# Kernel tuning notes

Measured on AMD Instinct MI355X. Metric: run time of the kernel, lower is better.

## Reference

```python
"""Hybrid autoregressive decoder layer with parallel head groups (Hymba-style).

One pre-norm layer. The token-mixing width D_MIX = D_MODEL is split into two head
groups that read the same RMS-normalised input through ONE combined input
projection: a chunked gated linear attention (GLA) group with a low-rank
data-dependent decay, and a MoBA block-sparse softmax attention group with
partial rotary positions. Their per-group outputs are concatenated and mixed by ONE
output projection. Then a pre-norm cross-attention into 256 memory tokens, a
pre-norm squared-ReLU MLP, and one final RMSNorm.

Inputs:  x (BATCH, SEQ, D_MODEL), mem (BATCH, N_MEM, D_MODEL), per-layer weights
         stacked on a leading DEPTH axis, final norm gain (D_MODEL,).
Output:  (BATCH, SEQ, D_MODEL)
"""
import jax
import jax.numpy as jnp
from jax import lax
import numpy as np

D_MODEL = 4096
BATCH = 4
SEQ = 4096
DEPTH = 1

EPS = 1e-6
N_MEM = 256
D_MIX = D_MODEL
GLA_HEADS = 8
GLA_DV = D_MIX // 2
GLA_DK = GLA_DV // 2
GLA_HEAD_V = GLA_DV // GLA_HEADS
GLA_GATE_RANK = 16
GLA_GATE_NORM = 16.0
GLA_CHUNK = 64
MOBA_WIDTH = D_MIX - GLA_DV
MOBA_HEAD_DIM = 128
MOBA_HEADS = MOBA_WIDTH // MOBA_HEAD_DIM
MOBA_BLOCK = 256
MOBA_TOPK = 3
MOBA_QCHUNK = 16
ROPE_THETA = 500000.0
ROPE_DIM = MOBA_HEAD_DIM // 4
CROSS_HEADS = 4
CROSS_HEAD_DIM = D_MODEL // CROSS_HEADS
D_FF = 4 * D_MODEL
IN_SIZES = (GLA_DK, GLA_DK, GLA_DV, GLA_GATE_RANK, GLA_DV, MOBA_WIDTH, MOBA_WIDTH, MOBA_WIDTH)
IN_WIDTH = 2 * GLA_DK + 2 * GLA_DV + GLA_GATE_RANK + 3 * MOBA_WIDTH


def rms_norm(x, g):
    xf = x.astype(jnp.float32)
    y = xf * lax.rsqrt(jnp.mean(xf * xf, axis=-1, keepdims=True) + EPS)
    return (y * g.astype(jnp.float32)).astype(x.dtype)


def partial_rotary(x, pos):
    half = ROPE_DIM // 2
    inv_freq = ROPE_THETA ** (-jnp.arange(0, ROPE_DIM, 2, dtype=jnp.float32) / ROPE_DIM)
    ang = pos.astype(jnp.float32)[:, None] * inv_freq[None, :]
    cos, sin = jnp.cos(ang), jnp.sin(ang)
    x1, x2, xp = x[..., :half], x[..., half:ROPE_DIM], x[..., ROPE_DIM:]
    rot = jnp.concatenate([x1 * cos - x2 * sin, x1 * sin + x2 * cos], axis=-1)
    return jnp.concatenate([rot.astype(x.dtype), xp], axis=-1)


def gla_chunked(q, k, v, g):
    B, H, S, dk = q.shape
    dv = v.shape[-1]
    C = GLA_CHUNK
    N = S // C
    f32 = jnp.float32
    out_dtype = v.dtype
    q = q.astype(f32) * (dk ** -0.5)
    k, v, g = k.astype(f32), v.astype(f32), g.astype(f32)
    q, k, g = (t.reshape(B, H, N, C, dk) for t in (q, k, g))
    v = v.reshape(B, H, N, C, dv)
    b = jnp.cumsum(g, axis=3)
    b_last = b[:, :, :, -1:, :]
    q_dec = q * jnp.exp(b)
    k_inv = k * jnp.exp(-b)
    k_end = k * jnp.exp(b_last - b)
    causal = jnp.tril(jnp.ones((C, C), dtype=bool))
    A = jnp.where(causal, jnp.einsum('bhnck,bhnsk->bhncs', q_dec, k_inv), 0.0)
    o_intra = jnp.einsum('bhncs,bhnsv->bhncv', A, v)
    dS = jnp.einsum('bhnsk,bhnsv->bhnkv', k_end, v)
    decay = jnp.exp(b_last[:, :, :, 0, :])

    def step(state, inp):
        d, ds = inp
        return state * d[..., None] + ds, state

    s0 = jnp.zeros((B, H, dk, dv), f32)
    _, s_before = lax.scan(step, s0, (jnp.moveaxis(decay, 2, 0), jnp.moveaxis(dS, 2, 0)))
    s_before = jnp.moveaxis(s_before, 0, 2)
    o_inter = jnp.einsum('bhnck,bhnkv->bhncv', q_dec, s_before)
    return (o_intra + o_inter).reshape(B, H, S, dv).astype(out_dtype)


def moba_attention(q, k, v):
    B, H, S, dh = q.shape
    L = MOBA_BLOCK
    NB = -(-S // L)
    pad = NB * L - S
    f32 = jnp.float32
    kp = jnp.pad(k, ((0, 0), (0, 0), (0, pad), (0, 0)))
    vp = jnp.pad(v, ((0, 0), (0, 0), (0, pad), (0, 0)))
    kb = kp.reshape(B, H, NB, L, dh)
    vb = vp.reshape(B, H, NB, L, dh)
    k_mean = jnp.mean(kb.astype(f32), axis=3)
    pos = jnp.arange(S)
    q_blk = pos // L
    gate = jnp.einsum('bhsd,bhnd->bhsn', q.astype(f32), k_mean)
    past = jnp.arange(NB)[None, :] < q_blk[:, None]
    gate = jnp.where(past, gate, -jnp.inf)
    topk = min(MOBA_TOPK, NB)
    _, sel = lax.top_k(gate, topk)
    sel_valid = sel < q_blk[:, None]

    QC = MOBA_QCHUNK
    NQ = S // QC
    qc = jnp.moveaxis(q.reshape(B, H, NQ, QC, dh), 2, 0)
    selc = jnp.moveaxis(sel.reshape(B, H, NQ, QC, topk), 2, 0)
    validc = jnp.moveaxis(sel_valid.reshape(B, H, NQ, QC, topk), 2, 0)
    starts = jnp.arange(NQ) * QC
    b_ix = jnp.arange(B)[:, None, None, None]
    h_ix = jnp.arange(H)[None, :, None, None]
    scale = dh ** -0.5

    def one_chunk(args):
        qq, ss, vv, start = args
        blk = start // L
        k_own = lax.dynamic_index_in_dim(kb, blk, axis=2, keepdims=False)
        v_own = lax.dynamic_index_in_dim(vb, blk, axis=2, keepdims=False)
        q_pos = start + jnp.arange(QC)
        k_pos = blk * L + jnp.arange(L)
        s_own = jnp.einsum('bhqd,bhkd->bhqk', qq, k_own).astype(f32) * scale
        s_own = jnp.where(k_pos[None, :] <= q_pos[:, None], s_own, -jnp.inf)
        k_sel = kb[b_ix, h_ix, ss]
        v_sel = vb[b_ix, h_ix, ss]
        s_sel = jnp.einsum('bhqd,bhqjkd->bhqjk', qq, k_sel).astype(f32) * scale
        s_sel = jnp.where(vv[..., None], s_sel, -jnp.inf).reshape(B, H, QC, topk * L)
        p = jax.nn.softmax(jnp.concatenate([s_own, s_sel], axis=-1), axis=-1)
        p_own = p[..., :L].astype(v.dtype)
        p_sel = p[..., L:].reshape(B, H, QC, topk, L).astype(v.dtype)
        return (jnp.einsum('bhqk,bhkd->bhqd', p_own, v_own)
                + jnp.einsum('bhqjk,bhqjkd->bhqd', p_sel, v_sel))

    o = lax.map(one_chunk, (qc, selc, validc, starts))
    return jnp.moveaxis(o, 0, 2).reshape(B, H, S, dh)


def hybrid_mixer(xn, w_in, w_gate_up, b_gate, gla_norm_g, w_out):
    B, S, _ = xn.shape
    proj = xn @ w_in
    gq, gk, gv, g_low, g_out, mq, mk, mv = jnp.split(
        proj, np.cumsum(IN_SIZES)[:-1].tolist(), axis=-1)

    def heads(t, n):
        return t.reshape(B, S, n, -1).transpose(0, 2, 1, 3)

    g_log = jax.nn.log_sigmoid((g_low @ w_gate_up + b_gate).astype(jnp.float32)) / GLA_GATE_NORM
    o_gla = gla_chunked(heads(gq, GLA_HEADS), heads(gk, GLA_HEADS),
                        heads(gv, GLA_HEADS), heads(g_log, GLA_HEADS))
    o_gla = rms_norm(o_gla.transpose(0, 2, 1, 3), gla_norm_g)
    o_gla = (o_gla * jax.nn.silu(g_out.reshape(B, S, GLA_HEADS, GLA_HEAD_V))).reshape(B, S, GLA_DV)

    pos = jnp.arange(S)
    q = partial_rotary(heads(mq, MOBA_HEADS), pos)
    k = partial_rotary(heads(mk, MOBA_HEADS), pos)
    o_moba = moba_attention(q, k, heads(mv, MOBA_HEADS))
    o_moba = o_moba.transpose(0, 2, 1, 3).reshape(B, S, MOBA_WIDTH)

    return jnp.concatenate([o_gla, o_moba], axis=-1) @ w_out


def cross_attention(hn, mem_n, w_cq, w_ck, w_cv, w_co):
    B, S, D = hn.shape
    M = mem_n.shape[1]
    q = (hn @ w_cq).reshape(B, S, CROSS_HEADS, CROSS_HEAD_DIM)
    k = (mem_n @ w_ck).reshape(B, M, CROSS_HEADS, CROSS_HEAD_DIM)
    v = (mem_n @ w_cv).reshape(B, M, CROSS_HEADS, CROSS_HEAD_DIM)
    s = jnp.einsum('bshd,bmhd->bhsm', q, k).astype(jnp.float32) * (CROSS_HEAD_DIM ** -0.5)
    p = jax.nn.softmax(s, axis=-1).astype(v.dtype)
    o = jnp.einsum('bhsm,bmhd->bshd', p, v).reshape(B, S, D)
    return o @ w_co


def squared_relu_mlp(hn, w_up, w_down):
    return jnp.square(jax.nn.relu(hn @ w_up)) @ w_down


def setup_inputs(seed: int = 0) -> dict:
    key = jax.random.key(seed)
    ks = jax.random.split(key, 20)
    f32 = jnp.float32

    def w(k, shape, fan_in):
        return jax.random.normal(k, shape, f32) * (fan_in ** -0.5)

    def gain(k, shape):
        return 1.0 + 0.02 * jax.random.normal(k, shape, f32)

    L = DEPTH
    return {
        'x': jax.random.normal(ks[0], (BATCH, SEQ, D_MODEL), f32),
        'mem': jax.random.normal(ks[1], (BATCH, N_MEM, D_MODEL), f32),
        'norm_mix_g': gain(ks[2], (L, D_MODEL)),
        'w_in': w(ks[3], (L, D_MODEL, IN_WIDTH), D_MODEL),
        'w_gate_up': w(ks[4], (L, GLA_GATE_RANK, GLA_DK), GLA_GATE_RANK),
        'b_gate': 0.1 * jax.random.normal(ks[5], (L, GLA_DK), f32),
        'gla_norm_g': gain(ks[6], (L, GLA_HEAD_V)),
        'w_out': w(ks[7], (L, D_MIX, D_MODEL), D_MIX),
        'norm_cross_g': gain(ks[8], (L, D_MODEL)),
        'norm_mem_g': gain(ks[9], (L, D_MODEL)),
        'w_cq': w(ks[10], (L, D_MODEL, D_MODEL), D_MODEL),
        'w_ck': w(ks[11], (L, D_MODEL, D_MODEL), D_MODEL),
        'w_cv': w(ks[12], (L, D_MODEL, D_MODEL), D_MODEL),
        'w_co': w(ks[13], (L, D_MODEL, D_MODEL), D_MODEL),
        'norm_mlp_g': gain(ks[14], (L, D_MODEL)),
        'w_up': w(ks[15], (L, D_MODEL, D_FF), D_MODEL),
        'w_down': w(ks[16], (L, D_FF, D_MODEL), D_FF),
        'norm_final_g': gain(ks[17], (D_MODEL,)),
    }


def reference(x, mem, norm_mix_g, w_in, w_gate_up, b_gate, gla_norm_g, w_out,
              norm_cross_g, norm_mem_g, w_cq, w_ck, w_cv, w_co,
              norm_mlp_g, w_up, w_down, norm_final_g):
    h = x
    for l in range(DEPTH):
        h = h + hybrid_mixer(rms_norm(h, norm_mix_g[l]), w_in[l], w_gate_up[l],
                             b_gate[l], gla_norm_g[l], w_out[l])
        h = h + cross_attention(rms_norm(h, norm_cross_g[l]), rms_norm(mem, norm_mem_g[l]),
                                w_cq[l], w_ck[l], w_cv[l], w_co[l])
        h = h + squared_relu_mlp(rms_norm(h, norm_mlp_g[l]), w_up[l], w_down[l])
    return rms_norm(h, norm_final_g)
```

## Files before the change

### kernel.hip

```cpp
#include <hip/hip_runtime.h>
#include <cstdio>
#include <cstdint>

#ifndef PROBE_DUP
#define PROBE_DUP 0
#define PROBE_DUP_N 1
#endif
#ifndef MK_ONE_LAUNCH
#define MK_ONE_LAUNCH 1
#endif

constexpr int BATCH = 4, SEQ = 4096, DM = 4096, T = BATCH * SEQ;
constexpr int NMEM = 256, TM = BATCH * NMEM;
constexpr int INW = 12304, IN_N = 12288, PROJ_LD = 6144;
constexpr int C_GQ = 0, C_GK = 1024, C_GV = 2048, C_GOUT = 4096;
constexpr size_t QKVH_T = (size_t)BATCH * 16 * SEQ * 128;
constexpr int DFF = 16384, U_LD = DFF + 64;
constexpr float EPS = 1e-6f;
constexpr int RQ_LD = DFF + 128;
constexpr int IN_Q0 = 6144;

constexpr size_t MiB = 1u << 20;
constexpr size_t WS_CTL = 0, CTL_ZERO_BYTES = 32768;
constexpr size_t WS_RSTDX = 1 * MiB, WS_RSTD1 = WS_RSTDX + 65536, WS_RSTD2 = WS_RSTD1 + 65536;
// ... 4 lines not shown
constexpr size_t WS_UQ = 8 * MiB, WS_WDQ = 268 * MiB;
constexpr size_t WS_PROJ = WS_BIG, WS_QKVH = WS_BIG + 192 * MiB, WS_OMIX = WS_BIG + 384 * MiB, WS_P = WS_BIG, WS_U = WS_BIG;

#define GAS __attribute__((address_space(1)))
#define LAS __attribute__((address_space(3)))
typedef unsigned short bf16_t;
typedef short bf16x8 __attribute__((ext_vector_type(8)));
typedef short s16x4 __attribute__((ext_vector_type(4)));
typedef float f32x2 __attribute__((ext_vector_type(2)));
typedef float f32x4 __attribute__((ext_vector_type(4)));
typedef float f32x16 __attribute__((ext_vector_type(16)));
typedef unsigned u32x2 __attribute__((ext_vector_type(2)));
typedef unsigned u32x4 __attribute__((ext_vector_type(4)));
typedef int i32x4 __attribute__((ext_vector_type(4)));

typedef _Float16 h16x2 __attribute__((ext_vector_type(2)));
typedef _Float16 h16x8 __attribute__((ext_vector_type(8)));
__device__ __forceinline__ unsigned cvt_pk_bf16(float lo, float hi) { unsigned r; asm volatile("v_cvt_pk_f16_f32 %0, %1, %2" : "=v"(r) : "v"(lo), "v"(hi)); return r; }
__device__ __forceinline__ float bf2f(unsigned short b) { return (float)__builtin_bit_cast(_Float16, b); }
__device__ __forceinline__ float bflo(unsigned w) { return (float)__builtin_bit_cast(h16x2, w)[0]; }
__device__ __forceinline__ float bfhi(unsigned w) { return (float)__builtin_bit_cast(h16x2, w)[1]; }
__device__ __forceinline__ f32x4 mfma16_h(bf16x8 a, bf16x8 b, f32x4 c) { return __builtin_amdgcn_mfma_f32_16x16x32_f16(__builtin_bit_cast(h16x8, a), __builtin_bit_cast(h16x8, b), c, 0, 0, 0); }
__device__ __forceinline__ f32x16 mfma32_h(bf16x8 a, bf16x8 b, f32x16 c) { return __builtin_amdgcn_mfma_f32_32x32x16_f16(__builtin_bit_cast(h16x8, a), __builtin_bit_cast(h16x8, b), c, 0, 0, 0); }

namespace pg8 {
constexpr int BM = 256, BK = 64, HALF = 128, HTB = HALF * BK * 2, STAGE_BYTES = 8 * HTB, NXCD = 8, WGM = 8;
__host__ __device__ __forceinline__ int lds_byte(int r, int c) { const int st = (r >> 4) * 2 + (c >> 5), rr = r & 15, cc = c & 31, ob = rr * 64 + cc * 2; return st * 1024 + (ob ^ (((ob >> 9) & 1) << 5)); }
__host__ __device__ __forceinline__ void stage_rc(int b, int& R, int& C) { const int st = b / 1024, sb = b % 1024, swz = sb ^ (((sb >> 9) & 1) << 5); R = (st >> 1) * 16 + swz / 64; C = (st & 1) * 32 + (swz % 64) / 2; }
__host__ __device__ __forceinline__ int perm32(int rho) { const int n = rho >> 4, i = rho & 15; return 8 * (i >> 2) + 4 * n + (i & 3); }
struct Unit { int pm, pn; };

struct StaticOrder {
    int nM, nN, nwg, G, c;
    __device__ void init(int M, int N, int G_, int c_) { nM = M / BM; nN = N / BM; nwg = nM * nN; G = G_; c = c_; }
    __device__ __forceinline__ bool next(int i, Unit& u) const {
        const long L = (long)i * G + c; if (L >= nwg) return false;
        int wgid = (int)L; { const int q = nwg / NXCD, r = nwg % NXCD, xcd = wgid % NXCD, off = wgid / NXCD; wgid = (xcd < r ? xcd * (q + 1) : r * (q + 1) + (xcd - r) * q) + off; }
        const int nig = WGM * nN, gid = wgid / nig, fm = gid * WGM, gsz = (nM - fm) < WGM ? (nM - fm) : WGM;
// ... 20 lines not shown
#pragma unroll
    for (int i = 0; i < 2; ++i) { int R, C; stage_rc(tid * 16 + i * 8192, R, C); const int Rb = Epi::PERM ? ((R & ~31) + perm32(R & 31)) : R;
        voffA[i] = (unsigned)(R * P.lda + C) * 2u; voffB[i] = (unsigned)(Rb * P.ldb + C) * 2u; }
    const size_t kstep = (size_t)(BK * 2);
    const size_t hstepA = (size_t)HALF * P.lda * 2, hstepB = (size_t)HALF * P.ldb * 2;
    const unsigned ldsw = (unsigned)wid * 1024u;
    const int aoff = lds_byte(wr * 64 + fr, fq * 8), boff = lds_byte(wc * 32 + fr, fq * 8);
#define PG8_SA(b, h) (((b) * 2 + (h)) * HTB)
#define PG8_SB(b, h) ((4 + (b) * 2 + (h)) * HTB)
#define PG8_STAGE(bufoff, gbase, voff) do { _Pragma("unroll") for (int _i = 0; _i < 2; ++_i) \
        __builtin_amdgcn_global_load_lds((const unsigned*)((const char*)(gbase) + (voff)[_i]), (LAS unsigned*)(lds + (bufoff) + ldsw + _i * 8192), 16, 0, 0); } while (0)
#define PG8_LDA(dst, b, h) do { _Pragma("unroll") for (int m = 0; m < 4; ++m) _Pragma("unroll") for (int k = 0; k < 2; ++k) dst[m][k] = *(const LAS bf16x8*)(lds + PG8_SA(b, h) + aoff + m * 2048 + k * 1024); } while (0)
#define PG8_LDB(dst, b, h) do { _Pragma("unroll") for (int n = 0; n < 2; ++n) _Pragma("unroll") for (int k = 0; k < 2; ++k) dst[n][k] = *(const LAS bf16x8*)(lds + PG8_SB(b, h) + boff + n * 2048 + k * 1024); } while (0)
#define PG8_MMA(ai, bj, At, Bt) do { __builtin_amdgcn_s_setprio(1); _Pragma("unroll") for (int m = 0; m < 4; ++m) _Pragma("unroll") for (int n = 0; n < 2; ++n) _Pragma("unroll") for (int k = 0; k < 2; ++k) { \
        if constexpr (I8) acc[ai][bj][m][n] = __builtin_amdgcn_mfma_i32_16x16x64_i8(__builtin_bit_cast(i32x4, Bt[n][k]), __builtin_bit_cast(i32x4, At[m][k]), acc[ai][bj][m][n], 0, 0, 0); \
        else acc[ai][bj][m][n] = mfma16_h(Bt[n][k], At[m][k], acc[ai][bj][m][n]); } __builtin_amdgcn_s_setprio(0); } while (0)
#define PG8_WAIT_V(n) asm volatile("s_waitcnt vmcnt(" #n ")" ::: "memory")
#define PG8_WAIT_L(n) asm volatile("s_waitcnt lgkmcnt(" #n ")" ::: "memory")
#define PG8_BAR __builtin_amdgcn_s_barrier()
#define PG8_SCHED __builtin_amdgcn_sched_barrier(0)
    Unit cur, nxt; int ui = 0;
    if (!S.next(0, cur)) return;
    typedef typename AccT<I8>::type acc_t;
    acc_t acc[2][2][4][2];
#pragma unroll
    for (int a = 0; a < 2; ++a)
#pragma unroll
        for (int b = 0; b < 2; ++b)
#pragma unroll
            for (int m = 0; m < 4; ++m)
#pragma unroll
// ... 66 lines not shown
        for (int ai = 0; ai < 2; ++ai)
#pragma unroll
            for (int m = 0; m < 4; ++m) { const int row = row0 + ai * HALF + m * 16; const float rs = rsv[ai][m]; bf16_t* rowp = O + (size_t)row * ldc + col0;
#pragma unroll
                for (int bj = 0; bj < 2; ++bj) { f32x4 v0 = acc[ai][bj][m][0] * rs, v1 = acc[ai][bj][m][1] * rs;
                    if (ACT == 1) {
#pragma unroll
                        for (int j = 0; j < 4; ++j) { const float a = fmaxf(v0[j], 0.f), b = fmaxf(v1[j], 0.f); v0[j] = a * a; v1[j] = b * b; } }
                    u32x4 w; w.x = cvt_pk_bf16(v0[0], v0[1]); w.y = cvt_pk_bf16(v0[2], v0[3]); w.z = cvt_pk_bf16(v1[0], v1[1]); w.w = cvt_pk_bf16(v1[2], v1[3]);
                    *(u32x4*)(rowp + bj * HALF) = w; } }
    }
};
struct EpiProjMoba {
    static constexpr bool PERM = true, AFTER_DRAIN = false;
    bf16_t* O; bf16_t* QH; const float* rowq; const float* cscale; const float* ropec; const float* ropes; int pn0;
    __device__ __forceinline__ void operator()(const i32x4 (&acc)[2][2][4][2], const Unit& u, int wr, int wc, int fr, int fq) const {
        const int row0 = u.pm * BM + wr * 64 + fr, col0 = u.pn * BM + wc * 32 + 8 * fq, pa = u.pn + pn0;
        f32x4 cs[2][2];
#pragma unroll
        for (int bj = 0; bj < 2; ++bj) { cs[bj][0] = *(const f32x4*)(cscale + col0 + bj * HALF); cs[bj][1] = *(const f32x4*)(cscale + col0 + bj * HALF + 4); }
        const bool hm = pa >= 24, rope = hm && (pa < 40) && (wc == 0);
        const int t3 = (pa - 24) >> 3, hp = (pa - 24) & 7;
        float rsv[2][4];
#pragma unroll
        for (int ai = 0; ai < 2; ++ai)
#pragma unroll
            for (int m = 0; m < 4; ++m) rsv[ai][m] = rowq[row0 + ai * HALF + m * 16];
        f32x4 nc0 = {1.f, 1.f, 1.f, 1.f}, nc1 = nc0, ns0 = {0.f, 0.f, 0.f, 0.f}, ns1 = ns0;
        if (rope) { const int pos = row0 & (SEQ - 1); const float* cp = ropec + pos * 16 + 8 * (fq & 1); const float* sp = ropes + pos * 16 + 8 * (fq & 1);
            nc0 = *(const f32x4*)cp; nc1 = *(const f32x4*)(cp + 4); ns0 = *(const f32x4*)sp; ns1 = *(const f32x4*)(sp + 4); }
#pragma unroll
        for (int ai = 0; ai < 2; ++ai)
#pragma unroll
            for (int m = 0; m < 4; ++m) { const int row = row0 + ai * HALF + m * 16; const float rs = rsv[ai][m];
                bf16_t* rowp = hm ? QH + (size_t)t3 * QKVH_T + ((size_t)((row >> 12) * 16 + 2 * hp) * SEQ + (row & (SEQ - 1))) * 128 + wc * 32 + 8 * fq : O + (size_t)row * PROJ_LD + pa * BM + wc * 32 + 8 * fq;
                const size_t bjstep = hm ? (size_t)SEQ * 128 : (size_t)HALF;
                f32x4 c0 = nc0, c1 = nc1, s0 = ns0, s1 = ns1;
                if (rope) {
                    if (ai * 4 + m < 7) { const int g1 = ai * 4 + m + 1, pos = (row0 + (g1 >> 2) * HALF + (g1 & 3) * 16) & (SEQ - 1); const float* cp = ropec + pos * 16 + 8 * (fq & 1); const float* sp = ropes + pos * 16 + 8 * (fq & 1);
                        nc0 = *(const f32x4*)cp; nc1 = *(const f32x4*)(cp + 4); ns0 = *(const f32x4*)sp; ns1 = *(const f32x4*)(sp + 4); }
                    if (fq < 2) { s0 = -s0; s1 = -s1; } }
#pragma unroll
                for (int bj = 0; bj < 2; ++bj) { const i32x4 a0 = acc[ai][bj][m][0], a1 = acc[ai][bj][m][1];
                    f32x4 v0 = (f32x4){(float)a0[0], (float)a0[1], (float)a0[2], (float)a0[3]} * cs[bj][0] * rs, v1 = (f32x4){(float)a1[0], (float)a1[1], (float)a1[2], (float)a1[3]} * cs[bj][1] * rs;
                    if (rope) { f32x4 p0, p1;
#pragma unroll
                        for (int j = 0; j < 4; ++j) { p0[j] = __shfl_xor(v0[j], 32); p1[j] = __shfl_xor(v1[j], 32); }
                        v0 = v0 * c0 + p0 * s0; v1 = v1 * c1 + p1 * s1; }
                    u32x4 w; w.x = cvt_pk_bf16(v0[0], v0[1]); w.y = cvt_pk_bf16(v0[2], v0[3]); w.z = cvt_pk_bf16(v1[0], v1[1]); w.w = cvt_pk_bf16(v1[2], v1[3]);
                    *(u32x4*)(rowp + bj * bjstep) = w; } }
    }
};
struct EpiUpI8 {
    static constexpr bool PERM = true, AFTER_DRAIN = false;
    bf16_t* O; int ldc; const float* rowq; const float* cscale;
    __device__ __forceinline__ void operator()(const i32x4 (&acc)[2][2][4][2], const Unit& u, int wr, int wc, int fr, int fq) const {
        const int row0 = u.pm * BM + wr * 64 + fr, col0 = u.pn * BM + wc * 32 + 8 * fq;
        f32x4 cs[2][2];
#pragma unroll
        for (int bj = 0; bj < 2; ++bj) { cs[bj][0] = *(const f32x4*)(cscale + col0 + bj * HALF); cs[bj][1] = *(const f32x4*)(cscale + col0 + bj * HALF + 4); }
        float rsv[2][4];
#pragma unroll
        for (int ai = 0; ai < 2; ++ai)
#pragma unroll
            for (int m = 0; m < 4; ++m) rsv[ai][m] = rowq[row0 + ai * HALF + m * 16];
// ... 204 lines not shown
        auto r0 = __builtin_amdgcn_permlane32_swap(a0, b0, false, false); auto r1 = __builtin_amdgcn_permlane32_swap(a1, b1, false, false); \
        u32x4 w = {r0[0], r1[0], r0[1], r1[1]}; OUT = *reinterpret_cast<bf16x8*>(&w); } while (0)
    PK4(p0, 0, pa0); PK4(p0, 8, pa1); PK4(p1, 0, pa2); PK4(p1, 8, pa3);
#undef PK4
}
template <int KB>
__device__ __forceinline__ void qkt(f32x16& p0, f32x16& p1, const char* K_lds, int r32, int hi, const bf16x8* qr) {
    p0 = f32x16{}; p1 = f32x16{};
    const char* kb[4];
#pragma unroll
    for (int dd = 0; dd < 4; ++dd) kb[dd] = K_lds + KB * SHM_K + KSWZ(r32, (dd * 16 + hi * 8) * 2);
#pragma unroll
    for (int d0 = 0; d0 < 8; ++d0) { const char* a = kb[d0 & 3] + (d0 >> 2) * 128;
        bf16x8 b0 = *reinterpret_cast<const bf16x8*>(a);
        bf16x8 b1 = *reinterpret_cast<const bf16x8*>(a + 32 * 256);
        p0 = mfma32_h(b0, qr[d0], p0);
        p1 = mfma32_h(b1, qr[d0], p1); }
}
template <int VB>
__device__ __forceinline__ void pv_tile(f32x16* o, int vb0, bf16x8 pa0, bf16x8 pa1, bf16x8 pa2, bf16x8 pa3) {
#define TRRD(dst, off) asm volatile("ds_read_b64_tr_b16 %0, %1 offset:%2" : "=&v"(dst) : "v"(vb0), "i"(off) : "memory")
#define PV_D0(d0) do { s16x4 l0, l1, l2, l3, h0, h1, h2, h3; constexpr int b_ = VB * SHM_V + v_rd_off(d0, 0, 0); \
        TRRD(l0, b_); TRRD(h0, b_ + 2048); TRRD(l1, b_ + 4096); TRRD(h1, b_ + 6144); TRRD(l2, b_ + 8192); TRRD(h2, b_ + 10240); TRRD(l3, b_ + 12288); TRRD(h3, b_ + 14336); \
        asm volatile("s_waitcnt lgkmcnt(0)" ::: "memory"); SBAR();   \
        o[d0] = mfma32_h(pa0, (bf16x8){l0[0], l0[1], l0[2], l0[3], h0[0], h0[1], h0[2], h0[3]}, o[d0]);   \
        o[d0] = mfma32_h(pa1, (bf16x8){l1[0], l1[1], l1[2], l1[3], h1[0], h1[1], h1[2], h1[3]}, o[d0]);   \
        o[d0] = mfma32_h(pa2, (bf16x8){l2[0], l2[1], l2[2], l2[3], h2[0], h2[1], h2[2], h2[3]}, o[d0]);   \
        o[d0] = mfma32_h(pa3, (bf16x8){l3[0], l3[1], l3[2], l3[3], h3[0], h3[1], h3[2], h3[3]}, o[d0]); } while (0)
    PV_D0(0); PV_D0(1); PV_D0(2); PV_D0(3);
#undef PV_D0
#undef TRRD
}
struct BlockRef { const bf16_t* Q; const bf16_t* K; const bf16_t* V; bf16_t* O; const float* km; int qb; };
struct Seam { bf16x8 qr[8]; bf16x8 st_v0, st_v1, st_k0, st_k1; };
#define ROWU(p, k0, half) ((const bf16_t*)((const char*)(p) + (size_t)((k0) + (half) * 32) * (LDQ * 2) + lane_ld))
#define VMW() asm volatile("s_waitcnt vmcnt(0)" ::: "memory")
#define VMWN(n) asm volatile("s_waitcnt vmcnt(%0)" :: "i"(n) : "memory")
#define SLOAD_H(Kp, Vp, k0) do { S.st_v0 = load8(ROWU(Vp, k0, 0)); S.st_v1 = load8(ROWU(Vp, k0, 1));              \
                         S.st_k0 = load8(ROWU(Kp, k0, 0)); S.st_k1 = load8(ROWU(Kp, k0, 1)); } while (0)
#define SWRITE_HK(bf) do { *(bf16x8*)(K_lds + (bf) * SHM_K + kws) = S.st_k0; *(bf16x8*)(K_lds + (bf) * SHM_K + kws + 32 * 256) = S.st_k1; } while (0)
#define SWRITE_HV(bf) do { *(bf16x8*)(V_lds + (bf) * SHM_V + vst0) = S.st_v0; *(bf16x8*)(V_lds + (bf) * SHM_V + vst1) = S.st_v1; } while (0)
#define SWRITE_H(bf) do { SWRITE_HV(bf); SWRITE_HK(bf); } while (0)
__device__ __forceinline__ void moba_prime(const BlockRef& cur, char* lds, Seam& S) {
// ... 189 lines not shown
        *(u32x4*)qp = qa; *(u32x4*)(qp + 8) = qb; *(u32x4*)kp = ka; *(u32x4*)(kp + 8) = kb;
        *(LAS u32x4*)(lds + GA_KI + mb::v_st(t, c0)) = ka; *(LAS u32x4*)(lds + GA_KI + mb::v_st(t, c0 + 8)) = kb;
    }
    __syncthreads();
    const int r = lane & 31, hh = lane >> 5;
    const int kbase = (int)(uintptr_t)(lds + GA_KI) + mb::v_rd_base(lane), vbase = (int)(uintptr_t)(lds + GA_VT + (wave >> 2) * 16384) + mb::v_rd_base(lane);
    bf16x8 vf[4];
    switch (wave & 3) {
        case 0: GLA_FRAG(vf[0], vbase, 0, 0); GLA_FRAG(vf[1], vbase, 0, 1); GLA_FRAG(vf[2], vbase, 0, 2); GLA_FRAG(vf[3], vbase, 0, 3); break;
        case 1: GLA_FRAG(vf[0], vbase, 1, 0); GLA_FRAG(vf[1], vbase, 1, 1); GLA_FRAG(vf[2], vbase, 1, 2); GLA_FRAG(vf[3], vbase, 1, 3); break;
        case 2: GLA_FRAG(vf[0], vbase, 2, 0); GLA_FRAG(vf[1], vbase, 2, 1); GLA_FRAG(vf[2], vbase, 2, 2); GLA_FRAG(vf[3], vbase, 2, 3); break;
        default: GLA_FRAG(vf[0], vbase, 3, 0); GLA_FRAG(vf[1], vbase, 3, 1); GLA_FRAG(vf[2], vbase, 3, 2); GLA_FRAG(vf[3], vbase, 3, 3); break;
    }
    bf16_t* ob = dSt + ((size_t)unit * 256 + 32 * wave + r) * 128 + 8 * hh;
#define GA_KB(kb_) do { f32x16 acc = {}; bf16x8 kf; \
        GLA_FRAG(kf, kbase, kb_, 0); acc = mfma32_h(kf, vf[0], acc); GLA_FRAG(kf, kbase, kb_, 1); acc = mfma32_h(kf, vf[1], acc); \
        GLA_FRAG(kf, kbase, kb_, 2); acc = mfma32_h(kf, vf[2], acc); GLA_FRAG(kf, kbase, kb_, 3); acc = mfma32_h(kf, vf[3], acc); \
          \
        u32x2 w[4]; \
        _Pragma("unroll") for (int g4 = 0; g4 < 4; ++g4) { const f32x4 dk = *(const LAS f32x4*)(lds + L_BT + ((kb_) * 32 + 8 * g4 + 4 * hh) * 4); \
            w[g4].x = cvt_pk_bf16(acc[4 * g4] * dk[0], acc[4 * g4 + 1] * dk[1]); w[g4].y = cvt_pk_bf16(acc[4 * g4 + 2] * dk[2], acc[4 * g4 + 3] * dk[3]); } \
        _Pragma("unroll") for (int p = 0; p < 2; ++p) { auto rx = __builtin_amdgcn_permlane32_swap(w[2 * p].x, w[2 * p + 1].x, false, false); auto ry = __builtin_amdgcn_permlane32_swap(w[2 * p].y, w[2 * p + 1].y, false, false); \
            u32x4 o4 = {rx[0], ry[0], rx[1], ry[1]}; *(u32x4*)(ob + (kb_) * 32 + 16 * p) = o4; } } while (0)
    GA_KB(0); GA_KB(1); GA_KB(2); GA_KB(3);
#undef GA_KB
    __syncthreads();
}
__device__ __forceinline__ void gc_unit(LAS unsigned char* lds, int unit, const bf16_t* proj, const bf16_t* dSt, const float* gnorm, bf16_t* omix, int tid, int wave, int lane) {
    const int n = unit & 63, bh = unit >> 6, b = bh >> 3, h = bh & 7;
    const size_t row0 = (size_t)b * SEQ + n * 64;
    bf16x8 sfr[8];
    { const bf16_t* sp = dSt + ((size_t)unit * 256 + 32 * wave + (lane & 31)) * 128 + (lane >> 5) * 8;
#pragma unroll
      for (int ks = 0; ks < 8; ++ks) sfr[ks] = *(const bf16x8*)(sp + ks * 16); }
    { const int t = tid >> 3, c0 = (tid & 7) * 16; const bf16_t* qp = proj + (row0 + t) * PROJ_LD + C_GQ + h * 128 + c0;
      const u32x4 q0 = *(const u32x4*)qp, q1 = *(const u32x4*)(qp + 8), k0 = *(const u32x4*)(qp + (C_GK - C_GQ)), k1 = *(const u32x4*)(qp + (C_GK - C_GQ) + 8);
      u32x4 vr[4]; load_v(vr, proj + row0 * PROJ_LD + C_GV + h * 256, tid);
      *(LAS u32x4*)(lds + L_QD + t * 272 + c0 * 2) = q0; *(LAS u32x4*)(lds + L_QD + t * 272 + c0 * 2 + 16) = q1;
      *(LAS u32x4*)(lds + L_KI + t * 272 + c0 * 2) = k0; *(LAS u32x4*)(lds + L_KI + t * 272 + c0 * 2 + 16) = k1;
      store_v(lds, L_VT, vr, tid); }
    __syncthreads();
    const int r = lane & 31, hh = lane >> 5;
    if (wave < 4) { const int ct = wave & 1, st = wave >> 1; f32x16 acc = {};
#pragma unroll
        for (int ks = 0; ks < 8; ++ks) { const bf16x8 a = *(const LAS bf16x8*)(lds + L_QD + (ct * 32 + r) * 272 + ks * 32 + hh * 16), bb = *(const LAS bf16x8*)(lds + L_KI + (st * 32 + r) * 272 + ks * 32 + hh * 16);
            acc = mfma32_h(a, bb, acc); }
#pragma unroll
        for (int i = 0; i < 16; ++i) { const int c = ct * 32 + crow(i, hh), s2 = st * 32 + r; const float val = (s2 <= c) ? acc[i] : 0.f;
            *(LAS unsigned short*)(lds + L_AT + c * 144 + s2 * 2) = f2bf1(val); } }
    __syncthreads();
    f32x16 o0 = {}, o1 = {};
    { const int vbase = (int)(uintptr_t)(lds + L_VT + (wave >> 2) * 16384) + mb::v_rd_base(lane); bf16x8 vf[4];
      switch (wave & 3) {
          case 0: GLA_FRAG(vf[0], vbase, 0, 0); GLA_FRAG(vf[1], vbase, 0, 1); GLA_FRAG(vf[2], vbase, 0, 2); GLA_FRAG(vf[3], vbase, 0, 3); break;
          case 1: GLA_FRAG(vf[0], vbase, 1, 0); GLA_FRAG(vf[1], vbase, 1, 1); GLA_FRAG(vf[2], vbase, 1, 2); GLA_FRAG(vf[3], vbase, 1, 3); break;
          case 2: GLA_FRAG(vf[0], vbase, 2, 0); GLA_FRAG(vf[1], vbase, 2, 1); GLA_FRAG(vf[2], vbase, 2, 2); GLA_FRAG(vf[3], vbase, 2, 3); break;
          default: GLA_FRAG(vf[0], vbase, 3, 0); GLA_FRAG(vf[1], vbase, 3, 1); GLA_FRAG(vf[2], vbase, 3, 2); GLA_FRAG(vf[3], vbase, 3, 3); break;
      }
#pragma unroll
      for (int ss = 0; ss < 4; ++ss) { const bf16x8 a0 = *(const LAS bf16x8*)(lds + L_AT + r * 144 + ss * 32 + hh * 16), a1 = *(const LAS bf16x8*)(lds + L_AT + (32 + r) * 144 + ss * 32 + hh * 16);
          o0 = mfma32_h(a0, vf[ss], o0); o1 = mfma32_h(a1, vf[ss], o1); } }
    {
#pragma unroll
      for (int ks = 0; ks < 8; ++ks) { const bf16x8 bb = sfr[ks];
          const bf16x8 a0 = *(const LAS bf16x8*)(lds + L_QD + r * 272 + ks * 32 + hh * 16), a1 = *(const LAS bf16x8*)(lds + L_QD + (32 + r) * 272 + ks * 32 + hh * 16);
          o0 = mfma32_h(a0, bb, o0); o1 = mfma32_h(a1, bb, o1); } }
    __syncthreads();
#pragma unroll
    for (int i = 0; i < 16; ++i) { const int c = crow(i, hh); *(LAS float*)(lds + L_OT + c * 1040 + (32 * wave + r) * 4) = o0[i]; *(LAS float*)(lds + L_OT + (32 + c) * 1040 + (32 * wave + r) * 4) = o1[i]; }
    __syncthreads();
    const f32x4 g = *((const f32x4*)gnorm + lane);
#pragma unroll
    for (int rr = 0; rr < 8; ++rr) { const int c = 8 * wave + rr; const f32x4 v = *(const LAS f32x4*)(lds + L_OT + c * 1040 + lane * 16);
        float ss = (v[0] * v[0] + v[1] * v[1]) + (v[2] * v[2] + v[3] * v[3]);
#pragma unroll
        for (int o = 1; o < 64; o <<= 1) ss += __shfl_xor(ss, o);
        const float rs = 1.0f / sqrtf(ss * (1.0f / 256.0f) + EPS);
        const u32x2 gw2 = *((const u32x2*)(proj + (row0 + c) * PROJ_LD + C_GOUT + h * 256) + lane);
        const float z0 = bflo(gw2.x), z1 = bfhi(gw2.x), z2 = bflo(gw2.y), z3 = bfhi(gw2.y);
        const float p0 = v[0] * rs * g[0] * (z0 / (1.0f + __expf(-z0))), p1 = v[1] * rs * g[1] * (z1 / (1.0f + __expf(-z1)));
        const float p2 = v[2] * rs * g[2] * (z2 / (1.0f + __expf(-z2))), p3 = v[3] * rs * g[3] * (z3 / (1.0f + __expf(-z3)));
// ... 288 lines not shown
    bf16_t* dSt = (bf16_t*)F.out;
    float* decay = (float*)(ws + WS_DECAY); bf16_t* W_glowT = (bf16_t*)(ws + WS_WGLOW);
    const int gw = F.vcu * NWAVES + F.wave, NGW = F.G * NWAVES;

    constexpr int NQB = (IN_N - IN_Q0) / 64;
    static_assert(NQB <= 200, "P0 needs some workgroups without an int8 in-projection block");
    if (IN(0)) {
        LAS float* scr = (LAS float*)(F.lds + F.wave * 17408);
        const int bx = (int)blockIdx.x;
        if (bx < NQB) {
            const int nb = IN_Q0 / 64 + bx, src0 = (nb * 64 >= 4096) ? 16 : 0;
            { const float* wsrc = w_in; const float* gsrc = g_mix; const int wv = F.wave;
              p0_pipe(8, [&](int i) { return p0_item(wsrc, INW, DM, gsrc, W_inT, IN_N / 64, src0, 0, (wv + 8 * i) * (IN_N / 64) + nb); }, scr, F.lane); }
            VM_WAIT(); __syncthreads();
            for (int p = 0; p < 4; ++p) { const int n = 64 * bx + 8 * F.wave + 2 * p; float s0, s1;
                quant_rows2(W_inT + (size_t)(IN_Q0 + n) * DM, W_inT + (size_t)(IN_Q0 + n + 1) * DM, W_inq + (size_t)n * DM, W_inq + (size_t)(n + 1) * DM, F.lane, s0, s1);
                if (F.lane == 0) { colq[n] = s0; colq[n + 1] = s1; } }
        } else {
            constexpr int I_INL = (DM / 64) * (IN_Q0 / 64);
            for (int it = (bx - NQB) * NWAVES + F.wave; it < I_INL; it += (256 - NQB) * NWAVES) { const int kb = it / (IN_Q0 / 64), nb = it % (IN_Q0 / 64);
                p0_transpose64(w_in, INW, DM, g_mix, W_inT, IN_N / 64, (nb * 64 >= 4096) ? 16 : 0, 0, scr, kb * (IN_N / 64) + nb, F.lane); }
        }
        { int m, mstep, mcnt;
          if (bx < NQB) { m = bx * 48 + F.wave * 6; mstep = 1; mcnt = 6; } else { m = NQB * 48 + (bx - NQB) * NWAVES + F.wave; mstep = (256 - NQB) * NWAVES; mcnt = T; }
          for (int j = 0; j < mcnt && m < T; ++j, m += mstep) {
            const f32x4* xr = (const f32x4*)(in_x + (size_t)m * DM) + F.lane; f32x4 v[16]; float s2 = 0.f;
#pragma unroll
            for (int j2 = 0; j2 < 16; ++j2) { v[j2] = __builtin_nontemporal_load(xr + 64 * j2); s2 += (v[j2][0] * v[j2][0] + v[j2][1] * v[j2][1]) + (v[j2][2] * v[j2][2] + v[j2][3] * v[j2][3]); }
            const float rs = 1.0f / sqrtf(wave_sum(s2) * (1.0f / DM) + EPS);
            float mx = 0.f;
#pragma unroll
            for (int j2 = 0; j2 < 16; ++j2) mx = fmaxf(fmaxf(mx, fmaxf(fabsf(v[j2][0]), fabsf(v[j2][1]))), fmaxf(fabsf(v[j2][2]), fabsf(v[j2][3])));
// ... 39 lines not shown
        { constexpr int I_SQ = (DM / 64) * (DM / 64), I_DN = (DFF / 64) * (DM / 64); static_assert(4 * I_SQ + I_DN == 256 * 128, "generic weight items");                            \
          const float* s_out = w_out; const float* s_ck = w_ck; const float* s_cv = w_cv; const float* s_co = w_co; const float* s_dn = w_down; const int it0 = bx * 128 + wv;   \
          p0_pipe(16, [&](int i) { int r = it0 + 8 * i;                                                                                                                             \
              if (r < I_SQ) return p0_item(s_out, DM, DM, nullptr, W_outT, DM / 64, 0, 0, r); r -= I_SQ;                                                                            \
              if (r < I_SQ) return p0_item(s_ck, DM, DM, nullptr, W_ckvT, DM / 64, 0, 0, r); r -= I_SQ;                                                                             \
              if (r < I_SQ) return p0_item(s_cv, DM, DM, nullptr, W_ckvT, DM / 64, 0, DM, r); r -= I_SQ;                                                                            \
              if (r < I_SQ) return p0_item(s_co, DM, DM, nullptr, W_coT, DM / 64, 0, 0, r); r -= I_SQ;                                                                              \
              return p0_item(s_dn, DM, DFF, nullptr, W_dnT, DM / 64, 0, 0, r); }, scr, ln);                                                                                     \
          for (int q = 0; q < 2; ++q) {                                                                                      \
              const int kk = bx * 16 + wv * 2 + q; const float g = g_cross[kk]; const f32x4* src = (const f32x4*)(w_cq + (size_t)kk * DM) + ln; u32x2* dst = (u32x2*)(W_cqb + (size_t)kk * DM) + ln;   \
              _Pragma("unroll") for (int j = 0; j < 16; ++j) { const f32x4 v = __builtin_nontemporal_load(src + 64 * j); u32x2 w; w.x = cvt_pk_bf16(v[0] * g, v[1] * g); w.y = cvt_pk_bf16(v[2] * g, v[3] * g); dst[64 * j] = w; } } }   \
                                                               \
        { const int it = F.vcu * NWAVES + wv, grp = it >> 1, kh = it & 1, i = ln & 15, kq = ln >> 4;                                                                    \
            const bf16_t* ap = hb + (size_t)(grp * 16 + i) * DM + kh * 2048 + kq * 8; const bf16_t* bp = W_glowT + (size_t)i * DM + kh * 2048 + kq * 8;                             \
            f32x4 acc = {0.f, 0.f, 0.f, 0.f};                                                                                                                                       \
            _Pragma("unroll 8") for (int k0 = 0; k0 < 2048; k0 += 32) acc = mfma16_h(*(const bf16x8*)(ap + k0), *(const bf16x8*)(bp + k0), acc);   \
            __syncthreads();                                                                                                                                                        \
            LAS f32x4* xch = (LAS f32x4*)F.lds + (wv >> 1) * 64 + ln;                                                                                                       \
            if (kh == 1) *xch = acc;                                                                                                                                                \
            __syncthreads();                                                                                                                                                        \
            if (kh == 0) { acc = acc + *xch;                                                                                                                                        \
                _Pragma("unroll") for (int r = 0; r < 4; ++r) { const int row = grp * 16 + 4 * kq + r; glow[(size_t)row * 16 + i] = acc[r] * rstd_x[row]; } } }                     \
        VM_WAIT(); __syncthreads(); } while (0)
        if (slot == 0) P2_SLICE();
        { pg8::StdPtrs P{(const char*)hb, (const char*)W_inT, DM, DM, DM, 0, 0}; pg8::StaticOrder S; S.init(T, IN_Q0, F.G, (int)blockIdx.x);
          pg8::EpiBf16<0> E{proj, PROJ_LD, rstd_x};
          pg8::gemm_phase<pg8::EpiBf16<0>, pg8::StaticOrder, pg8::StdPtrs, true>(F.lds, P, S, E); }
        if (slot == 1) P2_SLICE();
        { pg8::StdPtrs P{(const char*)xq, (const char*)W_inq, DM / 2, DM / 2, DM / 2, 0, 0}; pg8::StaticOrder S; S.init(T, IN_N - IN_Q0, F.G, (int)blockIdx.x);
          pg8::EpiProjMoba E{proj, qkvh, rowq, colq, ropec, ropes, IN_Q0 / 256};
          pg8::gemm_phase<pg8::EpiProjMoba, pg8::StaticOrder, pg8::StdPtrs, true, true>(F.lds, P, S, E); }
// ... 168 lines not shown
```

Before: 5.269 ms.

## Revert fp16 storage to bf16 and rework MoBA rope epilogue with permuted Q/K columns

Switches all intermediate storage and MFMA calls from fp16 back to bf16 (bf16 pack/unpack helpers and bf16 MFMA builtins). It also rewrites the MoBA projection epilogue: the rotary pairs now sit in the same lane, via a permuted column order applied to the quantized weight rows. This removes cross-lane shuffles, and cos/sin for successive row groups come from an angle-addition recurrence instead of per-row table loads. The recurrence may accumulate rounding error, and the permutation has to agree with how downstream consumers read Q/K.

New measurement: 5.153 ms. 2.2% less time.

```diff
diff --git a/kernel.hip b/kernel.hip
--- a/kernel.hip
+++ b/kernel.hip
@@ -42,14 +42,10 @@
 typedef unsigned u32x4 __attribute__((ext_vector_type(4)));
 typedef int i32x4 __attribute__((ext_vector_type(4)));
 
-typedef _Float16 h16x2 __attribute__((ext_vector_type(2)));
-typedef _Float16 h16x8 __attribute__((ext_vector_type(8)));
-__device__ __forceinline__ unsigned cvt_pk_bf16(float lo, float hi) { unsigned r; asm volatile("v_cvt_pk_f16_f32 %0, %1, %2" : "=v"(r) : "v"(lo), "v"(hi)); return r; }
-__device__ __forceinline__ float bf2f(unsigned short b) { return (float)__builtin_bit_cast(_Float16, b); }
-__device__ __forceinline__ float bflo(unsigned w) { return (float)__builtin_bit_cast(h16x2, w)[0]; }
-__device__ __forceinline__ float bfhi(unsigned w) { return (float)__builtin_bit_cast(h16x2, w)[1]; }
-__device__ __forceinline__ f32x4 mfma16_h(bf16x8 a, bf16x8 b, f32x4 c) { return __builtin_amdgcn_mfma_f32_16x16x32_f16(__builtin_bit_cast(h16x8, a), __builtin_bit_cast(h16x8, b), c, 0, 0, 0); }
-__device__ __forceinline__ f32x16 mfma32_h(bf16x8 a, bf16x8 b, f32x16 c) { return __builtin_amdgcn_mfma_f32_32x32x16_f16(__builtin_bit_cast(h16x8, a), __builtin_bit_cast(h16x8, b), c, 0, 0, 0); }
+__device__ __forceinline__ unsigned cvt_pk_bf16(float lo, float hi) { unsigned r; asm volatile("v_cvt_pk_bf16_f32 %0, %1, %2" : "=v"(r) : "v"(lo), "v"(hi)); return r; }
+__device__ __forceinline__ float bf2f(unsigned short b) { return __uint_as_float(((unsigned)b) << 16); }
+__device__ __forceinline__ float bflo(unsigned w) { return __uint_as_float(w << 16); }
+__device__ __forceinline__ float bfhi(unsigned w) { return __uint_as_float(w & 0xffff0000u); }
 
 namespace pg8 {
 constexpr int BM = 256, BK = 64, HALF = 128, HTB = HALF * BK * 2, STAGE_BYTES = 8 * HTB, NXCD = 8, WGM = 8;
@@ -100,7 +96,7 @@
 #define PG8_LDB(dst, b, h) do { _Pragma("unroll") for (int n = 0; n < 2; ++n) _Pragma("unroll") for (int k = 0; k < 2; ++k) dst[n][k] = *(const LAS bf16x8*)(lds + PG8_SB(b, h) + boff + n * 2048 + k * 1024); } while (0)
 #define PG8_MMA(ai, bj, At, Bt) do { __builtin_amdgcn_s_setprio(1); _Pragma("unroll") for (int m = 0; m < 4; ++m) _Pragma("unroll") for (int n = 0; n < 2; ++n) _Pragma("unroll") for (int k = 0; k < 2; ++k) { \
         if constexpr (I8) acc[ai][bj][m][n] = __builtin_amdgcn_mfma_i32_16x16x64_i8(__builtin_bit_cast(i32x4, Bt[n][k]), __builtin_bit_cast(i32x4, At[m][k]), acc[ai][bj][m][n], 0, 0, 0); \
-        else acc[ai][bj][m][n] = mfma16_h(Bt[n][k], At[m][k], acc[ai][bj][m][n]); } __builtin_amdgcn_s_setprio(0); } while (0)
+        else acc[ai][bj][m][n] = __builtin_amdgcn_mfma_f32_16x16x32_bf16(Bt[n][k], At[m][k], acc[ai][bj][m][n], 0, 0, 0); } __builtin_amdgcn_s_setprio(0); } while (0)
 #define PG8_WAIT_V(n) asm volatile("s_waitcnt vmcnt(" #n ")" ::: "memory")
 #define PG8_WAIT_L(n) asm volatile("s_waitcnt lgkmcnt(" #n ")" ::: "memory")
 #define PG8_BAR __builtin_amdgcn_s_barrier()
@@ -197,41 +193,39 @@
 struct EpiProjMoba {
     static constexpr bool PERM = true, AFTER_DRAIN = false;
     bf16_t* O; bf16_t* QH; const float* rowq; const float* cscale; const float* ropec; const float* ropes; int pn0;
+    __host__ __device__ static int qk_pos(int d) {
+        if (d < 32) { const int nn = d >> 4, t = d & 15; return 32 * (t >> 2) + 4 * nn + (t & 3); }
+        const int e = d - 32, wc = e / 24, r = e - 24 * wc; return 32 * wc + 8 * (1 + (r >> 3)) + (r & 7); }
     __device__ __forceinline__ void operator()(const i32x4 (&acc)[2][2][4][2], const Unit& u, int wr, int wc, int fr, int fq) const {
         const int row0 = u.pm * BM + wr * 64 + fr, col0 = u.pn * BM + wc * 32 + 8 * fq, pa = u.pn + pn0;
         f32x4 cs[2][2];
 #pragma unroll
         for (int bj = 0; bj < 2; ++bj) { cs[bj][0] = *(const f32x4*)(cscale + col0 + bj * HALF); cs[bj][1] = *(const f32x4*)(cscale + col0 + bj * HALF + 4); }
-        const bool hm = pa >= 24, rope = hm && (pa < 40) && (wc == 0);
+        const bool hm = pa >= 24, rope = hm && (pa < 40), rl = rope && (fq == 0);
         const int t3 = (pa - 24) >> 3, hp = (pa - 24) & 7;
-        float rsv[2][4];
-#pragma unroll
-        for (int ai = 0; ai < 2; ++ai)
-#pragma unroll
-            for (int m = 0; m < 4; ++m) rsv[ai][m] = rowq[row0 + ai * HALF + m * 16];
-        f32x4 nc0 = {1.f, 1.f, 1.f, 1.f}, nc1 = nc0, ns0 = {0.f, 0.f, 0.f, 0.f}, ns1 = ns0;
-        if (rope) { const int pos = row0 & (SEQ - 1); const float* cp = ropec + pos * 16 + 8 * (fq & 1); const float* sp = ropes + pos * 16 + 8 * (fq & 1);
-            nc0 = *(const f32x4*)cp; nc1 = *(const f32x4*)(cp + 4); ns0 = *(const f32x4*)sp; ns1 = *(const f32x4*)(sp + 4); }
-#pragma unroll
-        for (int ai = 0; ai < 2; ++ai)
+        float rsv[2][4]; f32x4 rcb[2], rsb[2], cd = {1.f, 1.f, 1.f, 1.f}, sd = {0.f, 0.f, 0.f, 0.f};
+#pragma unroll
+        for (int ai = 0; ai < 2; ++ai) { rcb[ai] = cd; rsb[ai] = sd;
+#pragma unroll
+            for (int m = 0; m < 4; ++m) rsv[ai][m] = rowq[row0 + ai * HALF + m * 16]; }
+        if (rope) { cd = *(const f32x4*)(ropec + 16 * 16 + 4 * wc); sd = *(const f32x4*)(ropes + 16 * 16 + 4 * wc);
+#pragma unroll
+            for (int ai = 0; ai < 2; ++ai) { const int pos = (row0 + ai * HALF) & (SEQ - 1); rcb[ai] = *(const f32x4*)(ropec + pos * 16 + 4 * wc); rsb[ai] = *(const f32x4*)(ropes + pos * 16 + 4 * wc); } }
+#pragma unroll
+        for (int ai = 0; ai < 2; ++ai) { f32x4 c = rcb[ai], sn = rsb[ai];
 #pragma unroll
             for (int m = 0; m < 4; ++m) { const int row = row0 + ai * HALF + m * 16; const float rs = rsv[ai][m];
                 bf16_t* rowp = hm ? QH + (size_t)t3 * QKVH_T + ((size_t)((row >> 12) * 16 + 2 * hp) * SEQ + (row & (SEQ - 1))) * 128 + wc * 32 + 8 * fq : O + (size_t)row * PROJ_LD + pa * BM + wc * 32 + 8 * fq;
                 const size_t bjstep = hm ? (size_t)SEQ * 128 : (size_t)HALF;
-                f32x4 c0 = nc0, c1 = nc1, s0 = ns0, s1 = ns1;
-                if (rope) {
-                    if (ai * 4 + m < 7) { const int g1 = ai * 4 + m + 1, pos = (row0 + (g1 >> 2) * HALF + (g1 & 3) * 16) & (SEQ - 1); const float* cp = ropec + pos * 16 + 8 * (fq & 1); const float* sp = ropes + pos * 16 + 8 * (fq & 1);
-                        nc0 = *(const f32x4*)cp; nc1 = *(const f32x4*)(cp + 4); ns0 = *(const f32x4*)sp; ns1 = *(const f32x4*)(sp + 4); }
-                    if (fq < 2) { s0 = -s0; s1 = -s1; } }
 #pragma unroll
                 for (int bj = 0; bj < 2; ++bj) { const i32x4 a0 = acc[ai][bj][m][0], a1 = acc[ai][bj][m][1];
                     f32x4 v0 = (f32x4){(float)a0[0], (float)a0[1], (float)a0[2], (float)a0[3]} * cs[bj][0] * rs, v1 = (f32x4){(float)a1[0], (float)a1[1], (float)a1[2], (float)a1[3]} * cs[bj][1] * rs;
-                    if (rope) { f32x4 p0, p1;
-#pragma unroll
-                        for (int j = 0; j < 4; ++j) { p0[j] = __shfl_xor(v0[j], 32); p1[j] = __shfl_xor(v1[j], 32); }
-                        v0 = v0 * c0 + p0 * s0; v1 = v1 * c1 + p1 * s1; }
+                    if (rope) { const f32x4 r0 = v0 * c - v1 * sn, r1 = v0 * sn + v1 * c;
+#pragma unroll
+                        for (int jj = 0; jj < 4; ++jj) { v0[jj] = rl ? r0[jj] : v0[jj]; v1[jj] = rl ? r1[jj] : v1[jj]; } }
                     u32x4 w; w.x = cvt_pk_bf16(v0[0], v0[1]); w.y = cvt_pk_bf16(v0[2], v0[3]); w.z = cvt_pk_bf16(v1[0], v1[1]); w.w = cvt_pk_bf16(v1[2], v1[3]);
-                    *(u32x4*)(rowp + bj * bjstep) = w; } }
+                    *(u32x4*)(rowp + bj * bjstep) = w; }
+                if (rope) { const f32x4 c2 = c * cd - sn * sd, s2 = sn * cd + c * sd; c = c2; sn = s2; } } }
     }
 };
 struct EpiUpI8 {
@@ -466,8 +460,8 @@
     for (int d0 = 0; d0 < 8; ++d0) { const char* a = kb[d0 & 3] + (d0 >> 2) * 128;
         bf16x8 b0 = *reinterpret_cast<const bf16x8*>(a);
         bf16x8 b1 = *reinterpret_cast<const bf16x8*>(a + 32 * 256);
-        p0 = mfma32_h(b0, qr[d0], p0);
-        p1 = mfma32_h(b1, qr[d0], p1); }
+        p0 = __builtin_amdgcn_mfma_f32_32x32x16_bf16(b0, qr[d0], p0, 0, 0, 0);
+        p1 = __builtin_amdgcn_mfma_f32_32x32x16_bf16(b1, qr[d0], p1, 0, 0, 0); }
 }
 template <int VB>
 __device__ __forceinline__ void pv_tile(f32x16* o, int vb0, bf16x8 pa0, bf16x8 pa1, bf16x8 pa2, bf16x8 pa3) {
@@ -475,10 +469,10 @@
 #define PV_D0(d0) do { s16x4 l0, l1, l2, l3, h0, h1, h2, h3; constexpr int b_ = VB * SHM_V + v_rd_off(d0, 0, 0); \
         TRRD(l0, b_); TRRD(h0, b_ + 2048); TRRD(l1, b_ + 4096); TRRD(h1, b_ + 6144); TRRD(l2, b_ + 8192); TRRD(h2, b_ + 10240); TRRD(l3, b_ + 12288); TRRD(h3, b_ + 14336); \
         asm volatile("s_waitcnt lgkmcnt(0)" ::: "memory"); SBAR();   \
-        o[d0] = mfma32_h(pa0, (bf16x8){l0[0], l0[1], l0[2], l0[3], h0[0], h0[1], h0[2], h0[3]}, o[d0]);   \
-        o[d0] = mfma32_h(pa1, (bf16x8){l1[0], l1[1], l1[2], l1[3], h1[0], h1[1], h1[2], h1[3]}, o[d0]);   \
-        o[d0] = mfma32_h(pa2, (bf16x8){l2[0], l2[1], l2[2], l2[3], h2[0], h2[1], h2[2], h2[3]}, o[d0]);   \
-        o[d0] = mfma32_h(pa3, (bf16x8){l3[0], l3[1], l3[2], l3[3], h3[0], h3[1], h3[2], h3[3]}, o[d0]); } while (0)
+        o[d0] = __builtin_amdgcn_mfma_f32_32x32x16_bf16(pa0, (bf16x8){l0[0], l0[1], l0[2], l0[3], h0[0], h0[1], h0[2], h0[3]}, o[d0], 0, 0, 0);   \
+        o[d0] = __builtin_amdgcn_mfma_f32_32x32x16_bf16(pa1, (bf16x8){l1[0], l1[1], l1[2], l1[3], h1[0], h1[1], h1[2], h1[3]}, o[d0], 0, 0, 0);   \
+        o[d0] = __builtin_amdgcn_mfma_f32_32x32x16_bf16(pa2, (bf16x8){l2[0], l2[1], l2[2], l2[3], h2[0], h2[1], h2[2], h2[3]}, o[d0], 0, 0, 0);   \
+        o[d0] = __builtin_amdgcn_mfma_f32_32x32x16_bf16(pa3, (bf16x8){l3[0], l3[1], l3[2], l3[3], h3[0], h3[1], h3[2], h3[3]}, o[d0], 0, 0, 0); } while (0)
     PV_D0(0); PV_D0(1); PV_D0(2); PV_D0(3);
 #undef PV_D0
 #undef TRRD
@@ -698,8 +692,8 @@
     }
     bf16_t* ob = dSt + ((size_t)unit * 256 + 32 * wave + r) * 128 + 8 * hh;
 #define GA_KB(kb_) do { f32x16 acc = {}; bf16x8 kf; \
-        GLA_FRAG(kf, kbase, kb_, 0); acc = mfma32_h(kf, vf[0], acc); GLA_FRAG(kf, kbase, kb_, 1); acc = mfma32_h(kf, vf[1], acc); \
-        GLA_FRAG(kf, kbase, kb_, 2); acc = mfma32_h(kf, vf[2], acc); GLA_FRAG(kf, kbase, kb_, 3); acc = mfma32_h(kf, vf[3], acc); \
+        GLA_FRAG(kf, kbase, kb_, 0); acc = __builtin_amdgcn_mfma_f32_32x32x16_bf16(kf, vf[0], acc, 0, 0, 0); GLA_FRAG(kf, kbase, kb_, 1); acc = __builtin_amdgcn_mfma_f32_32x32x16_bf16(kf, vf[1], acc, 0, 0, 0); \
+        GLA_FRAG(kf, kbase, kb_, 2); acc = __builtin_amdgcn_mfma_f32_32x32x16_bf16(kf, vf[2], acc, 0, 0, 0); GLA_FRAG(kf, kbase, kb_, 3); acc = __builtin_amdgcn_mfma_f32_32x32x16_bf16(kf, vf[3], acc, 0, 0, 0); \
           \
         u32x2 w[4]; \
         _Pragma("unroll") for (int g4 = 0; g4 < 4; ++g4) { const f32x4 dk = *(const LAS f32x4*)(lds + L_BT + ((kb_) * 32 + 8 * g4 + 4 * hh) * 4); \
@@ -728,7 +722,7 @@
     if (wave < 4) { const int ct = wave & 1, st = wave >> 1; f32x16 acc = {};
 #pragma unroll
         for (int ks = 0; ks < 8; ++ks) { const bf16x8 a = *(const LAS bf16x8*)(lds + L_QD + (ct * 32 + r) * 272 + ks * 32 + hh * 16), bb = *(const LAS bf16x8*)(lds + L_KI + (st * 32 + r) * 272 + ks * 32 + hh * 16);
-            acc = mfma32_h(a, bb, acc); }
+            acc = __builtin_amdgcn_mfma_f32_32x32x16_bf16(a, bb, acc, 0, 0, 0); }
 #pragma unroll
         for (int i = 0; i < 16; ++i) { const int c = ct * 32 + crow(i, hh), s2 = st * 32 + r; const float val = (s2 <= c) ? acc[i] : 0.f;
             *(LAS unsigned short*)(lds + L_AT + c * 144 + s2 * 2) = f2bf1(val); } }
@@ -743,12 +737,12 @@
       }
 #pragma unroll
       for (int ss = 0; ss < 4; ++ss) { const bf16x8 a0 = *(const LAS bf16x8*)(lds + L_AT + r * 144 + ss * 32 + hh * 16), a1 = *(const LAS bf16x8*)(lds + L_AT + (32 + r) * 144 + ss * 32 + hh * 16);
-          o0 = mfma32_h(a0, vf[ss], o0); o1 = mfma32_h(a1, vf[ss], o1); } }
+          o0 = __builtin_amdgcn_mfma_f32_32x32x16_bf16(a0, vf[ss], o0, 0, 0, 0); o1 = __builtin_amdgcn_mfma_f32_32x32x16_bf16(a1, vf[ss], o1, 0, 0, 0); } }
     {
 #pragma unroll
       for (int ks = 0; ks < 8; ++ks) { const bf16x8 bb = sfr[ks];
           const bf16x8 a0 = *(const LAS bf16x8*)(lds + L_QD + r * 272 + ks * 32 + hh * 16), a1 = *(const LAS bf16x8*)(lds + L_QD + (32 + r) * 272 + ks * 32 + hh * 16);
-          o0 = mfma32_h(a0, bb, o0); o1 = mfma32_h(a1, bb, o1); } }
+          o0 = __builtin_amdgcn_mfma_f32_32x32x16_bf16(a0, bb, o0, 0, 0, 0); o1 = __builtin_amdgcn_mfma_f32_32x32x16_bf16(a1, bb, o1, 0, 0, 0); } }
     __syncthreads();
 #pragma unroll
     for (int i = 0; i < 16; ++i) { const int c = crow(i, hh); *(LAS float*)(lds + L_OT + c * 1040 + (32 * wave + r) * 4) = o0[i]; *(LAS float*)(lds + L_OT + (32 + c) * 1040 + (32 * wave + r) * 4) = o1[i]; }
@@ -1067,8 +1061,9 @@
               p0_pipe(8, [&](int i) { return p0_item(wsrc, INW, DM, gsrc, W_inT, IN_N / 64, src0, 0, (wv + 8 * i) * (IN_N / 64) + nb); }, scr, F.lane); }
             VM_WAIT(); __syncthreads();
             for (int p = 0; p < 4; ++p) { const int n = 64 * bx + 8 * F.wave + 2 * p; float s0, s1;
-                quant_rows2(W_inT + (size_t)(IN_Q0 + n) * DM, W_inT + (size_t)(IN_Q0 + n + 1) * DM, W_inq + (size_t)n * DM, W_inq + (size_t)(n + 1) * DM, F.lane, s0, s1);
-                if (F.lane == 0) { colq[n] = s0; colq[n + 1] = s1; } }
+                const int na = n < 4096 ? (n & ~127) + pg8::EpiProjMoba::qk_pos(n & 127) : n, nb = n < 4096 ? (n & ~127) + pg8::EpiProjMoba::qk_pos((n + 1) & 127) : n + 1;
+                quant_rows2(W_inT + (size_t)(IN_Q0 + n) * DM, W_inT + (size_t)(IN_Q0 + n + 1) * DM, W_inq + (size_t)na * DM, W_inq + (size_t)nb * DM, F.lane, s0, s1);
+                if (F.lane == 0) { colq[na] = s0; colq[nb] = s1; } }
         } else {
             constexpr int I_INL = (DM / 64) * (IN_Q0 / 64);
             for (int it = (bx - NQB) * NWAVES + F.wave; it < I_INL; it += (256 - NQB) * NWAVES) { const int kb = it / (IN_Q0 / 64), nb = it % (IN_Q0 / 64);
@@ -1138,7 +1133,7 @@
         { const int it = F.vcu * NWAVES + wv, grp = it >> 1, kh = it & 1, i = ln & 15, kq = ln >> 4;                                                                    \
             const bf16_t* ap = hb + (size_t)(grp * 16 + i) * DM + kh * 2048 + kq * 8; const bf16_t* bp = W_glowT + (size_t)i * DM + kh * 2048 + kq * 8;                             \
             f32x4 acc = {0.f, 0.f, 0.f, 0.f};                                                                                                                                       \
-            _Pragma("unroll 8") for (int k0 = 0; k0 < 2048; k0 += 32) acc = mfma16_h(*(const bf16x8*)(ap + k0), *(const bf16x8*)(bp + k0), acc);   \
+            _Pragma("unroll 8") for (int k0 = 0; k0 < 2048; k0 += 32) acc = __builtin_amdgcn_mfma_f32_16x16x32_bf16(*(const bf16x8*)(ap + k0), *(const bf16x8*)(bp + k0), acc, 0, 0, 0);   \
             __syncthreads();                                                                                                                                                        \
             LAS f32x4* xch = (LAS f32x4*)F.lds + (wv >> 1) * 64 + ln;                                                                                                       \
             if (kh == 1) *xch = acc;                                                                                                                                                \
```
